# Performance work log

Measured on AMD Instinct MI355X. Metric: run time of the kernel, lower is better.

## Reference

```python
import jax
import jax.numpy as jnp
from jax import lax

D_MODEL = 1024
BATCH = 16
SEQ = 2048
DEPTH = 4

GRID_W = 64
CTX_LEN = 256
QBLK = 128
ROPE_THETA = 10000.0
EPS = 1e-6
NEG = -1e30
DH = 64
N_BRANCH = 4
BR_WIDTH = 8 * DH
H_A = 8
Q_LORA = 256
KV_LORA = 128
NOPE_A = 64
ROPE_A = 32
V_A = 64
H_B = 8
KV_B = 2
WINDOW = 128
H_C = 8
KH_MAX = 8
KW = 16
H_D = 8
KV_D = 2
D_FF = 256 * (-(-8 * D_MODEL // (3 * 256)))
MOD_CHUNKS = 6

IN_SPLITS = (
    ('a_cq', Q_LORA), ('a_ckv', KV_LORA), ('a_kr', ROPE_A),
    ('b_q', H_B * DH), ('b_k', KV_B * DH), ('b_v', KV_B * DH),
    ('c_q', H_C * DH), ('c_k', H_C * DH), ('c_v', H_C * DH),
    ('d_q', H_D * DH), ('d_k', KV_D * DH), ('d_v', KV_D * DH),
    ('gate', N_BRANCH * D_MODEL),
)
IN_COLS = sum(w for _, w in IN_SPLITS)


def rmsnorm(x, g):
    xf = x.astype(jnp.float32)
    y = xf * lax.rsqrt(jnp.mean(xf * xf, axis=-1, keepdims=True) + EPS)
    return (y * g.astype(jnp.float32)).astype(x.dtype)


def split_cols(p):
    out = {}
    off = 0
    for name, w in IN_SPLITS:
        out[name] = p[..., off:off + w]
        off += w
    return out


def heads(t, h):
    return t.reshape(t.shape[0], t.shape[1], h, t.shape[-1] // h)


def rope_1d(x, pos):
    d = x.shape[-1]
    inv = ROPE_THETA ** (-jnp.arange(d // 2, dtype=jnp.float32) * 2.0 / d)
    ang = pos.astype(jnp.float32)[:, None] * inv[None, :]
    cos = jnp.cos(ang)[:, None, :]
    sin = jnp.sin(ang)[:, None, :]
    xf = x.astype(jnp.float32)
    x1, x2 = xf[..., :d // 2], xf[..., d // 2:]
    return jnp.concatenate([x1 * cos - x2 * sin, x2 * cos + x1 * sin], axis=-1).astype(x.dtype)


def axial_rope(x, rows_pos, cols_pos):
    h = x.shape[-1] // 2
    return jnp.concatenate([rope_1d(x[..., :h], rows_pos), rope_1d(x[..., h:], cols_pos)], axis=-1)


def attend_dense(q, k, v, scale, sink=None):
    B, Tq, Hkv, G, dk = q.shape
    nb = Tq // QBLK
    qb = jnp.moveaxis(q.reshape(B, nb, QBLK, Hkv, G, dk), 1, 0)

    def block(qi):
        s = jnp.einsum('bqhgd,bkhd->bhgqk', qi, k, preferred_element_type=jnp.float32) * scale
        if sink is not None:
            sk = jnp.broadcast_to(sink.astype(jnp.float32)[None, :, :, None, None], s.shape[:-1] + (1,))
            p = jax.nn.softmax(jnp.concatenate([s, sk], axis=-1), axis=-1)[..., :-1]
        else:
            p = jax.nn.softmax(s, axis=-1)
        return jnp.einsum('bhgqk,bkhd->bqhgd', p.astype(v.dtype), v)

    o = lax.map(block, qb)
    return jnp.moveaxis(o, 0, 1).reshape(B, Tq, Hkv * G * v.shape[-1])


def attend_window(q, k, v, ck, cv, sink, scale):
    B, T, Hkv, G, d = q.shape
    L = ck.shape[1]
    nb = T // QBLK
    pad = ((0, 0), (QBLK, QBLK), (0, 0), (0, 0))

    def band(t):
        tp = jnp.pad(t, pad).reshape(B, nb + 2, QBLK, Hkv, t.shape[-1])
        tb = jnp.concatenate([tp[:, :-2], tp[:, 1:-1], tp[:, 2:]], axis=2)
        return jnp.moveaxis(tb, 1, 0)

    kb, vb = band(k), band(v)
    qb = jnp.moveaxis(q.reshape(B, nb, QBLK, Hkv, G, d), 1, 0)
    qi = jnp.arange(QBLK)[:, None] + QBLK
    kj = jnp.arange(3 * QBLK)[None, :]
    near = jnp.abs(qi - kj) <= WINDOW
    nloc = 3 * QBLK

    def block(args):
        n, qn, kn, vn = args
        kabs = n * QBLK - QBLK + kj
        valid = near & (kabs >= 0) & (kabs < T)
        s_loc = jnp.einsum('bqhgd,bkhd->bhgqk', qn, kn, preferred_element_type=jnp.float32) * scale
        s_loc = jnp.where(valid, s_loc, NEG)
        s_ctx = jnp.einsum('bqhgd,bkhd->bhgqk', qn, ck, preferred_element_type=jnp.float32) * scale
        s_snk = jnp.broadcast_to(sink.astype(jnp.float32)[None, :, :, None, None], s_loc.shape[:-1] + (1,))
        p = jax.nn.softmax(jnp.concatenate([s_loc, s_ctx, s_snk], axis=-1), axis=-1)
        p_loc = p[..., :nloc].astype(v.dtype)
        p_ctx = p[..., nloc:nloc + L].astype(v.dtype)
        return jnp.einsum('bhgqk,bkhd->bqhgd', p_loc, vn) + jnp.einsum('bhgqk,bkhd->bqhgd', p_ctx, cv)

    o = lax.map(block, (jnp.arange(nb), qb, kb, vb))
    return jnp.moveaxis(o, 0, 1).reshape(B, T, Hkv * G * d)


def attend_neighbourhood(q, k, v, ck, cv, rpb, scale):
    B, T, H, d = q.shape
    rows = T // GRID_W
    kh = min(KH_MAX, rows)
    nk = kh * GRID_W
    kg = k.reshape(B, rows, GRID_W, H, d)
    vg = v.reshape(B, rows, GRID_W, H, d)
    qg = jnp.moveaxis(q.reshape(B, rows, GRID_W, H, d), 1, 0)
    qc = jnp.arange(GRID_W)
    c0 = jnp.clip(qc - KW // 2, 0, GRID_W - KW)
    kc = jnp.arange(nk) % GRID_W
    kr_off = jnp.arange(nk) // GRID_W
    col_ok = (kc[None, :] >= c0[:, None]) & (kc[None, :] < c0[:, None] + KW)
    dc_idx = jnp.clip(kc[None, :] - qc[:, None], -(KW - 1), KW - 1) + (KW - 1)
    L = ck.shape[1]

    def row(args):
        r, qr = args
        r0 = jnp.clip(r - kh // 2, 0, rows - kh)
        kr = lax.dynamic_slice_in_dim(kg, r0, kh, axis=1).reshape(B, nk, H, d)
        vr = lax.dynamic_slice_in_dim(vg, r0, kh, axis=1).reshape(B, nk, H, d)
        dr_idx = jnp.clip(r0 + kr_off - r, -(KH_MAX - 1), KH_MAX - 1) + (KH_MAX - 1)
        bias = rpb[:, dr_idx[None, :], dc_idx].astype(jnp.float32)
        s_loc = jnp.einsum('bqhd,bkhd->bhqk', qr, kr, preferred_element_type=jnp.float32) * scale + bias
        s_loc = jnp.where(col_ok, s_loc, NEG)
        s_ctx = jnp.einsum('bqhd,bkhd->bhqk', qr, ck, preferred_element_type=jnp.float32) * scale
        p = jax.nn.softmax(jnp.concatenate([s_loc, s_ctx], axis=-1), axis=-1)
        p_loc = p[..., :nk].astype(v.dtype)
        p_ctx = p[..., nk:nk + L].astype(v.dtype)
        return jnp.einsum('bhqk,bkhd->bqhd', p_loc, vr) + jnp.einsum('bhqk,bkhd->bqhd', p_ctx, cv)

    o = lax.map(row, (jnp.arange(rows), qg))
    return jnp.moveaxis(o, 0, 1).reshape(B, T, H * d)


def gated_merge(gate_pre, branches, w_branch, w_out):
    o = jnp.stack(branches, axis=2)
    up = jnp.einsum('btnw,nwd->btnd', o, w_branch)
    g = jax.nn.sigmoid(gate_pre.reshape(up.shape))
    return jnp.sum(g * up, axis=2) @ w_out


def swiglu(u, w1, w2):
    a, b = jnp.split(u @ w1, 2, axis=-1)
    return (jax.nn.silu(a) * b) @ w2


def token_mixers(ux, uc, rows_pos, cols_pos, ctx_out, w_in, g_a_q, g_a_kv, w_a_uq, w_a_ukv,
                 sink_b, rpb_c, g_d_q, g_d_k, w_branch, w_out):
    B, T, _ = ux.shape
    L = uc.shape[1]
    px = split_cols(ux @ w_in)
    pc = split_cols(uc @ w_in)
    rope = lambda t: axial_rope(t, rows_pos, cols_pos)
    g_b = H_B // KV_B
    g_d = H_D // KV_D
    s_a = (NOPE_A + ROPE_A) ** -0.5
    s_h = DH ** -0.5

    def mla_q(p):
        return heads(rmsnorm(p['a_cq'], g_a_q) @ w_a_uq, H_A)

    def mla_kv(p, rotate):
        kv = heads(rmsnorm(p['a_ckv'], g_a_kv) @ w_a_ukv, H_A)
        kr = p['a_kr'][:, :, None, :]
        if rotate:
            kr = rope(kr)
        k = jnp.concatenate([kv[..., :NOPE_A], jnp.broadcast_to(kr, kv.shape[:-1] + (ROPE_A,))], axis=-1)
        return k, kv[..., NOPE_A:]

    qa = mla_q(px)
    qa = jnp.concatenate([qa[..., :NOPE_A], rope(qa[..., NOPE_A:])], axis=-1)
    ka, va = mla_kv(px, True)
    kca, vca = mla_kv(pc, False)
    oa = attend_dense(qa[:, :, :, None], jnp.concatenate([ka, kca], axis=1),
                      jnp.concatenate([va, vca], axis=1), s_a)

    qb = rope(heads(px['b_q'], H_B)).reshape(B, T, KV_B, g_b, DH)
    kb = rope(heads(px['b_k'], KV_B))
    vb = heads(px['b_v'], KV_B)
    kcb = heads(pc['b_k'], KV_B)
    vcb = heads(pc['b_v'], KV_B)
    sink = sink_b.reshape(KV_B, g_b)
    ob = attend_window(qb, kb, vb, kcb, vcb, sink, s_h)

    kcc = heads(pc['c_k'], H_C)
    vcc = heads(pc['c_v'], H_C)
    oc = attend_neighbourhood(heads(px['c_q'], H_C), heads(px['c_k'], H_C), heads(px['c_v'], H_C),
                              kcc, vcc, rpb_c, s_h)

    qd = rope(rmsnorm(heads(px['d_q'], H_D), g_d_q)).reshape(B, T, KV_D, g_d, DH)
    kd = rope(rmsnorm(heads(px['d_k'], KV_D), g_d_k))
    vd = heads(px['d_v'], KV_D)
    kcd = rmsnorm(heads(pc['d_k'], KV_D), g_d_k)
    vcd = heads(pc['d_v'], KV_D)
    od = attend_dense(qd, jnp.concatenate([kd, kcd], axis=1), jnp.concatenate([vd, vcd], axis=1), s_h)

    yx = gated_merge(px['gate'], (oa, ob, oc, od), w_branch, w_out)
    if not ctx_out:
        return yx, None

    oca = attend_dense(mla_q(pc)[:, :, :, None], kca, vca, s_a)
    ocb = attend_dense(heads(pc['b_q'], H_B).reshape(B, L, KV_B, g_b, DH), kcb, vcb, s_h, sink)
    occ = attend_dense(heads(pc['c_q'], H_C)[:, :, :, None], kcc, vcc, s_h)
    ocd = attend_dense(rmsnorm(heads(pc['d_q'], H_D), g_d_q).reshape(B, L, KV_D, g_d, DH), kcd, vcd, s_h)
    yc = gated_merge(pc['gate'], (oca, ocb, occ, ocd), w_branch, w_out)
    return yx, yc


def setup_inputs(seed: int = 0) -> dict:
    key = jax.random.key(seed)
    ks = jax.random.split(key, 23)
    f32 = jnp.float32

    def nrm(k, shape, std):
        return jax.random.normal(k, shape, f32) * std

    def gain(k, n):
        return 1.0 + 0.05 * jax.random.normal(k, (DEPTH, n), f32)

    L = DEPTH
    return {
        'x': nrm(ks[0], (BATCH, SEQ, D_MODEL), 1.0),
        'c': nrm(ks[1], (BATCH, D_MODEL), 1.0),
        'ctx': nrm(ks[2], (BATCH, CTX_LEN, D_MODEL), 1.0),
        'c_ctx': nrm(ks[3], (D_MODEL,), 1.0),
        'w_mod': nrm(ks[4], (L, D_MODEL, MOD_CHUNKS * D_MODEL), 0.5 * D_MODEL ** -0.5),
        'b_mod': nrm(ks[5], (L, MOD_CHUNKS * D_MODEL), 0.02),
        'g_pre_mix': gain(ks[6], D_MODEL),
        'g_post_mix': gain(ks[7], D_MODEL),
        'g_pre_ffn': gain(ks[8], D_MODEL),
        'g_post_ffn': gain(ks[9], D_MODEL),
        'w_in': nrm(ks[10], (L, D_MODEL, IN_COLS), D_MODEL ** -0.5),
        'g_a_q': gain(ks[11], Q_LORA),
        'g_a_kv': gain(ks[12], KV_LORA),
        'w_a_uq': nrm(ks[13], (L, Q_LORA, H_A * (NOPE_A + ROPE_A)), Q_LORA ** -0.5),
        'w_a_ukv': nrm(ks[14], (L, KV_LORA, H_A * (NOPE_A + V_A)), KV_LORA ** -0.5),
        'sink_b': nrm(ks[15], (L, H_B), 0.5),
        'rpb_c': nrm(ks[16], (L, H_C, 2 * KH_MAX - 1, 2 * KW - 1), 0.2),
        'g_d_q': gain(ks[17], DH),
        'g_d_k': gain(ks[18], DH),
        'w_branch': nrm(ks[19], (L, N_BRANCH, BR_WIDTH, D_MODEL), BR_WIDTH ** -0.5),
        'w_out': nrm(ks[20], (L, D_MODEL, D_MODEL), D_MODEL ** -0.5),
        'w_ffn_in': nrm(ks[21], (L, D_MODEL, 2 * D_FF), D_MODEL ** -0.5),
        'w_ffn_out': nrm(ks[22], (L, D_FF, D_MODEL), D_FF ** -0.5),
    }
# ... rest of the reference not shown
```

## Files before the change

kernel.hip:

```cpp
#include <hip/hip_runtime.h>
#include <hip/hip_cooperative_groups.h>
#include <cstdio>
#include <cstdint>
namespace cg = cooperative_groups;

typedef unsigned short bf16_t;
typedef short bf16x8 __attribute__((ext_vector_type(8)));
typedef short bf16x4 __attribute__((ext_vector_type(4)));
typedef float f32x4 __attribute__((ext_vector_type(4)));
typedef float f32x2 __attribute__((ext_vector_type(2)));
typedef unsigned u32x2 __attribute__((ext_vector_type(2)));
typedef unsigned u32x4 __attribute__((ext_vector_type(4)));
#define DEV __device__ __forceinline__

constexpr int DM = 1024, NBATCH = 16, SEQ = 2048, CTX = 256, DEPTH = 4;
constexpr int NCH = 2, BPC = NBATCH / NCH, LAT_C = BPC * SEQ, CTX_C = BPC * CTX, MC = LAT_C + CTX_C, MTOT = MC * NCH;
constexpr int INC = 7584, NPROJ = 3584, NWIN = 7680, PJLD = 2816, DFF = 2816, VTROWS = 1280;
#ifndef REP_G
#define REP_G 1
#endif
#ifndef REP_M
#define REP_M 1
#endif
#ifndef REP_A
// ... 83 lines not shown
        const unsigned char* cB = sB + cur * 16384 + (wn * NFT * 16 + fr) * 128;
#pragma unroll
        for (int ks = 0; ks < 2; ++ks) {
            const int ro = ks ? rofs1 : rofs0;
            bf16x8 af[4], wf[NFT];
#pragma unroll
            for (int tt = 0; tt < 4; ++tt) af[tt] = *(const bf16x8*)(cA + tt * 2048 + ro);
#pragma unroll
            for (int ft = 0; ft < NFT; ++ft) wf[ft] = *(const bf16x8*)(cB + ft * 2048 + ro);
#pragma unroll
            for (int ft = 0; ft < NFT; ++ft)
#pragma unroll
                for (int tt = 0; tt < 4; ++tt) acc[ft][tt] = SWAP ? mfma16(af[tt], wf[ft], acc[ft][tt]) : mfma16(wf[ft], af[tt], acc[ft][tt]);
        }
        __syncthreads();
    }
}

DEV bool tile_xcd(int q, int x, int nM, int nN, int& m, int& n) {
    const int j = q >> 5, w = q & 31;
    const int pp = (((j >> 1) * 8 + x) << 1) + (j & 1);
    const int npn = nN >> 2;
    if (pp >= (nM >> 3) * npn) return false;
    const int pm = pp / npn, pn = pp - pm * npn;
    m = pm * 8 + (w & 7); n = pn * 4 + (w >> 3);
    return true;
}
#define TILE_LOOP(nM, nN) const int x_ = bid & 7, spx_ = G >> 3; int mt, nt; for (int q_ = bid >> 3; tile_xcd(q_, x_, nM, nN, mt, nt); q_ += spx_)

DEV int srccol(int mapid, int n) {
    switch (mapid) {
    case 0:
        if (n < 2816) { const int rho = n & 255; n = (n & ~255) + ((rho >> 5) & 3) * 64 + (rho >> 7) * 32 + (rho & 31); }
        if (n < 384) return n;
        if (n < 896) return n - 384 + 416;
        if (n < 1024) return n - 896 + 928;
        if (n < 1536) return n - 1024 + 1184;
        if (n < 2048) return n - 1536 + 1696;
        if (n < 2560) return n - 2048 + 2720;
        if (n < 2688) return n - 2560 + 3232;
        if (n < 2720) return n - 2688 + 384;
        if (n < 2816) return -1;
        if (n < 2944) return n - 2816 + 1056;
        if (n < 3456) return n - 2944 + 2208;
        if (n < 3584) return n - 3456 + 3360;
        return n - 3584 + 3488;
    case 1: if (n < 512) return (n >> 6) * 96 + (n & 63); { const int q = n - 512; return (q >> 5) * 96 + 64 + (q & 31); }
    case 2: if (n < 512) return (n >> 6) * 128 + (n & 63); { const int q = n - 512; return (q >> 6) * 128 + 64 + (q & 63); }
    case 4: { const int pn = n >> 8, bj = (n >> 7) & 1, wc = (n >> 5) & 3, s = (n >> 4) & 1, f = n & 15; return s * DFF + pn * 128 + bj * 64 + wc * 16 + f; }
    default: return n;
    }
}
DEV void conv_tile(const float* __restrict__ src, int lds_, int K, bf16_t* __restrict__ dst, int n0, int k0, int mapid, const float* rowscale, float* st) {
    const int tid = ltid();
    {
        const int n = tid & 63, kk = tid >> 6; const int sc_ = srccol(mapid, n0 + n);
#pragma unroll
        for (int i = 0; i < 16; ++i) {
            const int k = kk * 16 + i;
            float v = sc_ >= 0 ? src[(size_t)(k0 + k) * lds_ + sc_] : 0.f;
            if (rowscale) v *= rowscale[k0 + k];
            st[k * 65 + n] = v;
        }
    }
    __syncthreads();
    {
        const int n = tid >> 2, kq = tid & 3; u32x4 w0, w1;
        const float* s = st + (kq * 16) * 65 + n;
        w0.x = pk_bf16(s[0 * 65], s[1 * 65]); w0.y = pk_bf16(s[2 * 65], s[3 * 65]); w0.z = pk_bf16(s[4 * 65], s[5 * 65]); w0.w = pk_bf16(s[6 * 65], s[7 * 65]);
        w1.x = pk_bf16(s[8 * 65], s[9 * 65]); w1.y = pk_bf16(s[10 * 65], s[11 * 65]); w1.z = pk_bf16(s[12 * 65], s[13 * 65]); w1.w = pk_bf16(s[14 * 65], s[15 * 65]);
        bf16_t* d = dst + (size_t)(n0 + n) * K + k0 + kq * 16;
        *(u32x4*)d = w0; *(u32x4*)(d + 8) = w1;
    }
    __syncthreads();
}
constexpr int CONV_TILES = 4880;
DEV void conv_job(const P& p, int layer, int t, float* st) {
    if (t < 1920) { conv_tile(p.w_in + (size_t)layer * DM * INC, INC, 1024, p.WinT, (t >> 4) * 64, (t & 15) * 64, 0, nullptr, st); return; }
    t -= 1920;
    if (t < 48) { conv_tile(p.w_a_uq + (size_t)layer * 256 * 768, 768, 256, p.WuqT, (t >> 2) * 64, (t & 3) * 64, 1, p.g_a_q + layer * 256, st); return; }
    t -= 48;
    if (t < 32) { conv_tile(p.w_a_ukv + (size_t)layer * 128 * 1024, 1024, 128, p.WukvT, (t >> 1) * 64, (t & 1) * 64, 2, p.g_a_kv + layer * 128, st); return; }
    t -= 32;
    if (t < 512) { const int n = t >> 7, r = t & 127; conv_tile(p.w_branch + ((size_t)layer * 4 + n) * 512 * 1024, 1024, 512, p.WbrT + (size_t)n * 1024 * 512, (r >> 3) * 64, (r & 7) * 64, 3, nullptr, st); return; }
    t -= 512;
    if (t < 256) { conv_tile(p.w_out + (size_t)layer * 1024 * 1024, 1024, 1024, p.WoutT, (t >> 4) * 64, (t & 15) * 64, 3, nullptr, st); return; }
    t -= 256;
    if (t < 1408) { conv_tile(p.w_ffn_in + (size_t)layer * 1024 * 2 * DFF, 2 * DFF, 1024, p.Wf1T, (t >> 4) * 64, (t & 15) * 64, 4, nullptr, st); return; }
    t -= 1408;
    { const int nt = t / 44, kt = t - nt * 44; conv_tile(p.w_ffn_out + (size_t)layer * DFF * 1024, 1024, DFF, p.Wf2T, nt * 64, kt * 64, 3, nullptr, st); }
}

DEV void mod_item(const P& p, int item, unsigned char* smraw) {
    const int tid = ltid(), lane = tid & 63, wid = uni(tid >> 6);
    float* sc = (float*)smraw;
    const int l = item / 96, cgp = item - l * 96;
    for (int i = tid; i < 17 * 1024; i += 256) {
        const int r = i >> 10, k = i & 1023; const float v = r < 16 ? p.c[r * 1024 + k] : p.c_ctx[k];
        sc[i] = v * frcp(1.f + fexp2(-v * LOG2E));
    }
    __syncthreads();
    float acc[17];
#pragma unroll
    for (int r = 0; r < 17; ++r) acc[r] = 0.f;
    const float* w = p.w_mod + ((size_t)l * 1024 + wid * 256) * 6144 + cgp * 64 + lane;
    for (int k = 0; k < 256; k += 4) {
        const float w0 = w[(size_t)k * 6144], w1 = w[(size_t)(k + 1) * 6144], w2 = w[(size_t)(k + 2) * 6144], w3 = w[(size_t)(k + 3) * 6144];
#pragma unroll
        for (int r = 0; r < 17; ++r) { const f32x4 s = *(const f32x4*)(sc + r * 1024 + wid * 256 + k); acc[r] += s[0] * w0 + s[1] * w1 + s[2] * w2 + s[3] * w3; }
    }
    __syncthreads();
    float* red = (float*)smraw;
#pragma unroll
    for (int r = 0; r < 17; ++r) red[(wid * 17 + r) * 64 + lane] = acc[r];
    __syncthreads();
    for (int i = tid; i < 17 * 64; i += 256) {
        const int r = i >> 6, ci = i & 63;
        const float v = red[(0 * 17 + r) * 64 + ci] + red[(1 * 17 + r) * 64 + ci] + red[(2 * 17 + r) * 64 + ci] + red[(3 * 17 + r) * 64 + ci] + p.b_mod[l * 6144 + cgp * 64 + ci];
        p.mod[((size_t)l * 17 + r) * 6144 + cgp * 64 + ci] = v;
    }
    __syncthreads();
}

DEV void r_phase(const P& p, int mode, int layer, int vb, int VG, int g_lo, int g_hi) {
    const int tid_ = ltid(), lane = tid_ & 63, wid = uni(tid_ >> 6);
    const int nw = VG * 4;
    for (int g = g_lo + vb * 4 + wid; g < g_hi; g += nw) {
        const int ch = g / MC, local = g - ch * MC;
        const float* hin; float* hout; const float* mod;
        if (local < LAT_C) {
            const int idx = ch * LAT_C + local; const int b = idx >> 11;
            hin = (mode == 0 ? p.x : p.out) + (size_t)idx * 1024; hout = p.out + (size_t)idx * 1024; mod = p.mod + ((size_t)layer * 17 + b) * 6144;
        } else {
            const int idx = ch * CTX_C + local - LAT_C;
            hin = (mode == 0 ? p.ctx : p.hc) + (size_t)idx * 1024; hout = p.hc + (size_t)idx * 1024; mod = p.mod + ((size_t)layer * 17 + 16) * 6144;
        }
        f32x4 h[4];
#pragma unroll
        for (int i = 0; i < 4; ++i) h[i] = *(const f32x4*)(hin + (i * 64 + lane) * 4);
        if (mode != 0) {
            f32x4 y[4]; float ss = 0.f;
#pragma unroll
            for (int i = 0; i < 4; ++i) {
                const u32x2 w = *(const u32x2*)((mode == 1 ? p.YC + (size_t)local * 1024 : p.U + (size_t)g * 1024) + (i * 64 + lane) * 4);
                y[i] = (f32x4){__uint_as_float(w.x << 16), __uint_as_float(w.x & 0xffff0000u), __uint_as_float(w.y << 16), __uint_as_float(w.y & 0xffff0000u)};
                ss += y[i][0] * y[i][0] + y[i][1] * y[i][1] + y[i][2] * y[i][2] + y[i][3] * y[i][3];
            }
            ss = wave_sum(ss);
            const float rs = rsqrtf(ss * (1.f / 1024.f) + 1e-6f);
            const float* gp = (mode == 1 ? p.g_post_mix : p.g_post_ffn) + layer * 1024;
            const float* ga = mod + (mode == 1 ? 2048 : 5120);
#pragma unroll
            for (int i = 0; i < 4; ++i) {
                const f32x4 gg = *(const f32x4*)(gp + (i * 64 + lane) * 4), aa = *(const f32x4*)(ga + (i * 64 + lane) * 4);
                h[i] = h[i] + aa * (y[i] * rs * gg);
            }
        }
#pragma unroll
        for (int i = 0; i < 4; ++i) *(f32x4*)(hout + (i * 64 + lane) * 4) = h[i];
        const int nl = (mode == 2) ? layer + 1 : layer;
        if (nl < DEPTH) {
            float ss = 0.f;
#pragma unroll
            for (int i = 0; i < 4; ++i) ss += h[i][0] * h[i][0] + h[i][1] * h[i][1] + h[i][2] * h[i][2] + h[i][3] * h[i][3];
            ss = wave_sum(ss);
            const float rs = rsqrtf(ss * (1.f / 1024.f) + 1e-6f);
            const float* gpre = (mode == 1 ? p.g_pre_ffn : p.g_pre_mix) + nl * 1024;
// ... 343 lines not shown
    for (int tt = 0; tt < 4; ++tt) {
        bf16_t* dst = p.MB + (size_t)(m0 + wm * 64 + tt * 16 + fr) * 1024 + n0 + wn * 32 + fq * 4;
        store4(dst, tot[0][tt]); store4(dst + 16, tot[1][tt]);
    }
}
DEV void store_tile_T(const f32x4 (&acc)[4][4], bf16_t* base, int ld, int row0, int col0) {
    const int tid_ = ltid(), lane = tid_ & 63, wid = uni(tid_ >> 6), wm = wid & 1, wn = wid >> 1, fr = lane & 15, fq = lane >> 4;
#pragma unroll
    for (int tt = 0; tt < 4; ++tt) {
        bf16_t* dst = base + (size_t)(row0 + wm * 64 + tt * 16 + fr) * ld + col0 + wn * 64 + fq * 4;
#pragma unroll
        for (int ft = 0; ft < 4; ++ft) store4(dst + ft * 16, acc[ft][tt]);
    }
}

namespace pg8 {
#define PG8_LAS __attribute__((address_space(3)))
constexpr int BM = 256, BK = 64, HALF = 128, HTB = HALF * BK * 2  , STAGE_BYTES = 8 * HTB, NXCD = 8, WGM = 8;

__host__ __device__ __forceinline__ int lds_byte(int r, int c) { const int st = (r >> 4) * 2 + (c >> 5), rr = r & 15, cc = c & 31, ob = rr * 64 + cc * 2; return st * 1024 + (ob ^ (((ob >> 9) & 1) << 5)); }
__host__ __device__ __forceinline__ void stage_rc(int b, int& R, int& C) { const int st = b / 1024, sb = b % 1024, swz = sb ^ (((sb >> 9) & 1) << 5); R = (st >> 1) * 16 + swz / 64; C = (st & 1) * 32 + (swz % 64) / 2; }
__host__ __device__ __forceinline__ int perm32(int rho) { const int n = rho >> 4, i = rho & 15; return 8 * (i >> 2) + 4 * n + (i & 3); }

struct Unit { int pm, pn; };
struct Gemm { const bf16_t* A; const bf16_t* Bt; int M, N, K; };

template <class Epi, class Sched, bool ALIGN_EPI = false, bool SP2 = false, bool SWAPMMA = false>
__device__ __forceinline__ void gemm_phase(PG8_LAS unsigned char* lds, const Gemm g, const Sched& S, const Epi& E) {
    int tid = threadIdx.x; asm volatile("" : "+v"(tid));
    const int wid = __builtin_amdgcn_readfirstlane(tid >> 6), lane = tid & 63, wr = wid >> 2, wc = wid & 3, fr = lane & 15, fq = lane >> 4;
    const int K = g.K, nt = K / BK;
    unsigned voffA[2], voffB[2];
#pragma unroll
    for (int i = 0; i < 2; ++i) { int R, C; stage_rc(tid * 16 + i * 8192, R, C); const int Rb = Epi::PERM ? ((R & ~31) + perm32(R & 31)) : R;
        voffA[i] = (unsigned)(R * K + C) * 2u; voffB[i] = (unsigned)(Rb * K + C) * 2u; }
    const size_t kstep = (size_t)(BK * 2);
    const size_t hstep = (size_t)HALF * K * 2;
    const size_t tstep = 2 * hstep;
    const unsigned ldsw = (unsigned)wid * 1024u;
    const int aoff = lds_byte(wr * 64 + fr, fq * 8), boff = lds_byte(wc * 32 + fr, fq * 8);
#define PG8_SA(b, h) (((b) * 2 + (h)) * HTB)
#define PG8_SB(b, h) ((4 + (b) * 2 + (h)) * HTB)
#define PG8_STAGE(bufoff, gbase, voff) do { _Pragma("unroll") for (int _i = 0; _i < 2; ++_i) \
        __builtin_amdgcn_global_load_lds((const unsigned*)((const char*)(gbase) + (voff)[_i]), (PG8_LAS unsigned*)(lds + (bufoff) + ldsw + _i * 8192), 16, 0, 0); } while (0)
#define PG8_LDA(dst, b, h) do { _Pragma("unroll") for (int m = 0; m < 4; ++m) _Pragma("unroll") for (int k = 0; k < 2; ++k) dst[m][k] = *(const PG8_LAS bf16x8*)(lds + PG8_SA(b, h) + aoff + m * 2048 + k * 1024); } while (0)
#define PG8_LDB(dst, b, h) do { _Pragma("unroll") for (int n = 0; n < 2; ++n) _Pragma("unroll") for (int k = 0; k < 2; ++k) dst[n][k] = *(const PG8_LAS bf16x8*)(lds + PG8_SB(b, h) + boff + n * 2048 + k * 1024); } while (0)
#define PG8_MMA(ai, bj, At, Bt) do { __builtin_amdgcn_s_setprio(1); _Pragma("unroll") for (int m = 0; m < 4; ++m) _Pragma("unroll") for (int n = 0; n < 2; ++n) _Pragma("unroll") for (int k = 0; k < 2; ++k) \
        acc[ai][bj][m][n] = SWAPMMA ? __builtin_amdgcn_mfma_f32_16x16x32_bf16(At[m][k], Bt[n][k], acc[ai][bj][m][n], 0, 0, 0) : __builtin_amdgcn_mfma_f32_16x16x32_bf16(Bt[n][k], At[m][k], acc[ai][bj][m][n], 0, 0, 0); __builtin_amdgcn_s_setprio(0); } while (0)
#define PG8_WAIT_V(n) asm volatile("s_waitcnt vmcnt(" #n ")" ::: "memory")
#define PG8_WAIT_L(n) asm volatile("s_waitcnt lgkmcnt(" #n ")" ::: "memory")
#define PG8_BAR __builtin_amdgcn_s_barrier()
#define PG8_SCHED __builtin_amdgcn_sched_barrier(0)
    Unit cur, nxt; int ui = 0;
    if (!S.next(0, cur)) return;
    f32x4 acc[2][2][4][2];
#pragma unroll
    for (int a = 0; a < 2; ++a)
#pragma unroll
        for (int b = 0; b < 2; ++b)
#pragma unroll
            for (int m = 0; m < 4; ++m)
#pragma unroll
                for (int n = 0; n < 2; ++n) acc[a][b][m][n] = (f32x4){0.f, 0.f, 0.f, 0.f};
    bf16x8 At[4][2], B0[2][2], B1[2][2];
    const char* cA = (const char*)g.A + (size_t)cur.pm * tstep; const char* cB = (const char*)g.Bt + (size_t)cur.pn * tstep;
    S.a_ready(cur);
    if constexpr (SP2) {
        PG8_STAGE(PG8_SB(0, 0), cB, voffB); PG8_STAGE(PG8_SB(0, 1), cB + hstep, voffB); PG8_STAGE(PG8_SA(0, 0), cA, voffA); PG8_STAGE(PG8_SA(0, 1), cA + hstep, voffA);
        if (wr == 1) PG8_BAR;
        PG8_WAIT_V(2); PG8_BAR;
        PG8_STAGE(PG8_SB(1, 0), cB + kstep, voffB); PG8_STAGE(PG8_SA(1, 0), cA + kstep, voffA); PG8_STAGE(PG8_SB(1, 1), cB + hstep + kstep, voffB);
        PG8_WAIT_V(6); PG8_BAR;
    } else {
        PG8_STAGE(PG8_SB(0, 0), cB, voffB); PG8_STAGE(PG8_SA(0, 0), cA, voffA); PG8_STAGE(PG8_SB(0, 1), cB + hstep, voffB); PG8_STAGE(PG8_SA(0, 1), cA + hstep, voffA);
        if (wr == 1) PG8_BAR;
        PG8_WAIT_V(4); PG8_BAR;
        PG8_STAGE(PG8_SB(1, 0), cB + kstep, voffB); PG8_STAGE(PG8_SA(1, 0), cA + kstep, voffA); PG8_STAGE(PG8_SB(1, 1), cB + hstep + kstep, voffB);
        PG8_WAIT_V(6); PG8_BAR;
    }
    for (;;) {
        const bool has_next = S.next(ui + 1, nxt);
        const char* nA = has_next ? (const char*)g.A + (size_t)nxt.pm * tstep : cA; const char* nB = has_next ? (const char*)g.Bt + (size_t)nxt.pn * tstep : cB;
        for (int t = 0; t < nt; t += 2) {
            const bool last = (t == nt - 2);
            const char* a1 = cA + (size_t)(t + 1) * kstep;
            const char* a2 = last ? nA : cA + (size_t)(t + 2) * kstep; const char* b2 = last ? nB : cB + (size_t)(t + 2) * kstep;
            const char* a3 = a2 + kstep; const char* b3 = b2 + kstep;
            if (last && has_next) S.a_ready(nxt);
            if constexpr (SP2) {
            PG8_LDB(B0, 0, 0); PG8_LDB(B1, 0, 1); PG8_SCHED; PG8_LDA(At, 0, 0); PG8_STAGE(PG8_SA(1, 1), a1 + hstep, voffA);
            PG8_WAIT_V(8); PG8_WAIT_L(0); PG8_BAR; PG8_MMA(0, 0, At, B0); PG8_MMA(0, 1, At, B1); PG8_BAR; PG8_SCHED;
            PG8_LDA(At, 0, 1); PG8_STAGE(PG8_SB(0, 0), b2, voffB); PG8_STAGE(PG8_SB(0, 1), b2 + hstep, voffB); PG8_STAGE(PG8_SA(0, 0), a2, voffA);
            PG8_WAIT_V(8); PG8_WAIT_L(0); PG8_BAR; PG8_MMA(1, 0, At, B0); PG8_MMA(1, 1, At, B1); PG8_BAR; PG8_SCHED;
            PG8_LDB(B0, 1, 0); PG8_LDB(B1, 1, 1); PG8_SCHED; PG8_LDA(At, 1, 0); PG8_STAGE(PG8_SA(0, 1), a2 + hstep, voffA);
            PG8_WAIT_V(8); PG8_WAIT_L(0); PG8_BAR; PG8_MMA(0, 0, At, B0); PG8_MMA(0, 1, At, B1); PG8_BAR; PG8_SCHED;
            PG8_LDA(At, 1, 1); PG8_STAGE(PG8_SB(1, 0), b3, voffB); PG8_STAGE(PG8_SB(1, 1), b3 + hstep, voffB); PG8_STAGE(PG8_SA(1, 0), a3, voffA);
            PG8_WAIT_V(8); PG8_WAIT_L(0); PG8_BAR; PG8_MMA(1, 0, At, B0); PG8_MMA(1, 1, At, B1); PG8_BAR; PG8_SCHED;
            } else {
            PG8_LDB(B0, 0, 0); PG8_SCHED; PG8_LDA(At, 0, 0); PG8_STAGE(PG8_SA(1, 1), a1 + hstep, voffA);
            PG8_WAIT_L(8); PG8_BAR; PG8_WAIT_L(0); PG8_MMA(0, 0, At, B0); PG8_BAR; PG8_SCHED;
            PG8_LDB(B1, 0, 1); PG8_STAGE(PG8_SB(0, 0), b2, voffB);
            PG8_BAR; PG8_WAIT_L(0); PG8_MMA(0, 1, At, B1); PG8_BAR;
            PG8_LDA(At, 0, 1); PG8_STAGE(PG8_SA(0, 0), a2, voffA);
            PG8_BAR; PG8_WAIT_L(0); PG8_MMA(1, 0, At, B0); PG8_BAR; PG8_SCHED;
            PG8_STAGE(PG8_SB(0, 1), b2 + hstep, voffB);
            PG8_WAIT_V(6); PG8_BAR; PG8_MMA(1, 1, At, B1); PG8_BAR;
            PG8_LDB(B0, 1, 0); PG8_SCHED; PG8_LDA(At, 1, 0); PG8_STAGE(PG8_SA(0, 1), a2 + hstep, voffA);
            PG8_WAIT_L(8); PG8_BAR; PG8_WAIT_L(0); PG8_MMA(0, 0, At, B0); PG8_BAR; PG8_SCHED;
            PG8_LDB(B1, 1, 1); PG8_STAGE(PG8_SB(1, 0), b3, voffB);
            PG8_BAR; PG8_WAIT_L(0); PG8_MMA(0, 1, At, B1); PG8_BAR;
            PG8_LDA(At, 1, 1); PG8_STAGE(PG8_SA(1, 0), a3, voffA);
            PG8_BAR; PG8_WAIT_L(0); PG8_MMA(1, 0, At, B0); PG8_BAR; PG8_SCHED;
            PG8_STAGE(PG8_SB(1, 1), b3 + hstep, voffB);
            PG8_WAIT_V(6); PG8_BAR; PG8_MMA(1, 1, At, B1); PG8_BAR;
            }
        }
        if constexpr (ALIGN_EPI) { if (wr == 0) PG8_BAR; }
        if constexpr (!Epi::AFTER_DRAIN) { E(acc, cur, wr, wc, fr, fq); S.done(cur); }
        if (!has_next) break;
#pragma unroll
        for (int a = 0; a < 2; ++a)
#pragma unroll
            for (int b = 0; b < 2; ++b)
#pragma unroll
                for (int m = 0; m < 4; ++m)
#pragma unroll
                    for (int n = 0; n < 2; ++n) acc[a][b][m][n] = (f32x4){0.f, 0.f, 0.f, 0.f};
        cur = nxt; cA = nA; cB = nB; ++ui;
        if constexpr (ALIGN_EPI) { if (wr == 1) PG8_BAR; }
    }
    PG8_WAIT_V(0);
    if constexpr (!ALIGN_EPI) { if (wr == 0) PG8_BAR; }
    PG8_BAR;
    if constexpr (Epi::AFTER_DRAIN) { E.fused(acc, cur, wr, wc, fr, fq, lds, wid, lane); S.done(cur); }
#undef PG8_SA
#undef PG8_SB
#undef PG8_STAGE
#undef PG8_LDA
#undef PG8_LDB
#undef PG8_MMA
#undef PG8_WAIT_V
#undef PG8_WAIT_L
#undef PG8_BAR
#undef PG8_SCHED
}
}

struct XSched {
    int nN, nunits, G, c;
    DEV bool next(int i, pg8::Unit& u) const {
        const int L = i * G + c; if (L >= nunits) return false;
        const int U = ((nunits & 7) == 0 && (G & 7) == 0) ? (L & 7) * (nunits >> 3) + (L >> 3) : L;
        u.pm = U / nN; u.pn = U - u.pm * nN; return true;
    }
    DEV void a_ready(const pg8::Unit&) const {}
    DEV void done(const pg8::Unit&) const {}
};
struct EpiStoreT {
    static constexpr bool PERM = false, AFTER_DRAIN = false;
    bf16_t* out; int ld; int row_off;
    DEV void operator()(const f32x4 (&acc)[2][2][4][2], const pg8::Unit& u, int wr, int wc, int fr, int fq) const {
#pragma unroll
        for (int ai = 0; ai < 2; ++ai)
#pragma unroll
            for (int m = 0; m < 4; ++m) {
                bf16_t* d = out + (size_t)(row_off + u.pm * 256 + ai * 128 + wr * 64 + m * 16 + fr) * ld + u.pn * 256 + wc * 32 + fq * 4;
#pragma unroll
                for (int bj = 0; bj < 2; ++bj)
#pragma unroll
                    for (int n = 0; n < 2; ++n) store4(d + bj * 128 + n * 16, acc[ai][bj][m][n]);
            }
    }
};
struct EpiSwiglu {
    static constexpr bool PERM = false, AFTER_DRAIN = false;
    bf16_t* act;
    DEV void operator()(const f32x4 (&acc)[2][2][4][2], const pg8::Unit& u, int wr, int wc, int fr, int fq) const {
#pragma unroll
        for (int ai = 0; ai < 2; ++ai)
#pragma unroll
            for (int m = 0; m < 4; ++m) {
                bf16_t* d = act + (size_t)(u.pm * 256 + ai * 128 + wr * 64 + m * 16 + fr) * DFF + u.pn * 128 + wc * 16 + fq * 4;
#pragma unroll
                for (int bj = 0; bj < 2; ++bj) {
                    const f32x4 a = acc[ai][bj][m][0], b = acc[ai][bj][m][1]; f32x4 r;
#pragma unroll
                    for (int j = 0; j < 4; ++j) r[j] = a[j] * frcp(1.f + fexp2(-a[j] * LOG2E)) * b[j];
                    store4(d + bj * 64, r);
                }
            }
    }
};
struct EpiVT {
    static constexpr bool PERM = false, AFTER_DRAIN = false;
    bf16_t* vt;
    DEV void operator()(const f32x4 (&acc)[2][2][4][2], const pg8::Unit& u, int wr, int wc, int fr, int fq) const {
#pragma unroll
        for (int bj = 0; bj < 2; ++bj)
#pragma unroll
            for (int n = 0; n < 2; ++n) {
                bf16_t* d = vt + (size_t)(u.pn * 256 + bj * 128 + wc * 32 + n * 16 + fr) * MC + u.pm * 256 + wr * 64 + fq * 8;
#pragma unroll
                for (int ai = 0; ai < 2; ++ai)
#pragma unroll
                    for (int m = 0; m < 4; ++m) store4(d + ai * 128 + (m >> 1) * 32 + (m & 1) * 4, acc[ai][bj][m][n]);
            }
    }
};
struct EpiGate {
    static constexpr bool PERM = false, AFTER_DRAIN = false;
    unsigned char* g8;
    DEV void operator()(const f32x4 (&acc)[2][2][4][2], const pg8::Unit& u, int wr, int wc, int fr, int fq) const {
#pragma unroll
        for (int ai = 0; ai < 2; ++ai)
#pragma unroll
            for (int m = 0; m < 4; ++m) {
                unsigned char* d = g8 + (size_t)(u.pm * 256 + ai * 128 + wr * 64 + m * 16 + fr) * 4096 + u.pn * 256 + wc * 32 + fq * 4;
#pragma unroll
                for (int bj = 0; bj < 2; ++bj)
#pragma unroll
                    for (int n = 0; n < 2; ++n) {
                        const f32x4 a = acc[ai][bj][m][n]; unsigned w = 0;
#pragma unroll
                        for (int j = 0; j < 4; ++j) { const float s = frcp(1.f + fexp2(-a[j] * LOG2E)); w |= ((unsigned)(s * 255.f + 0.5f)) << (8 * j); }
                        *(unsigned*)(d + bj * 128 + n * 16) = w;
                    }
            }
    }
};
struct EpiGemm1 {
    static constexpr bool PERM = false, AFTER_DRAIN = false;
    const P* pp; int layer;
    DEV void operator()(const f32x4 (&acc)[2][2][4][2], const pg8::Unit& u, int wr, int wc, int fr, int fq) const {
        const int slab = u.pn * 256 + wc * 64; const bool lat = u.pm * 256 < LAT_C;
        if (slab >= 2752) return;
#pragma unroll
        for (int ai = 0; ai < 2; ++ai)
#pragma unroll
            for (int m = 0; m < 4; ++m) {
                f32x4 v[4] = {acc[ai][0][m][0], acc[ai][0][m][1], acc[ai][1][m][0], acc[ai][1][m][1]};
                gemm1_row(v, u.pm * 256 + ai * 128 + wr * 64 + m * 16 + fr, slab, lat, *pp, layer, fq);
            }
    }
};

#define LAS __attribute__((address_space(3)))
#define XB_TMO      128
#define XB_XCNT(j)  (256  + 64 * (j))
#define XB_XSUB(j)  (1280 + 64 * (j))
#define XB_XGEN(j)  (2304 + 64 * (j))
#define XB_TOP      3328
#define XB_TOPGEN   3392
#define XCD_BAR_WORDS 3456
#define XB_SPIN_CAP (1u << 18)

__device__ __forceinline__ unsigned xb_ld(unsigned* p)              { return __hip_atomic_load(p, __ATOMIC_RELAXED, __HIP_MEMORY_SCOPE_AGENT); }
__device__ __forceinline__ unsigned xb_add(unsigned* p, unsigned v) { return __hip_atomic_fetch_add(p, v, __ATOMIC_RELAXED, __HIP_MEMORY_SCOPE_AGENT); }
__device__ __forceinline__ unsigned xb_xcc_id() { return (unsigned)__builtin_amdgcn_s_getreg((3 << 11) | 20) & 0xFu; }
#define XB_SPIN(cond, bar) do { unsigned _sp = 0; while (cond) { __builtin_amdgcn_s_sleep(1); \
    if ((++_sp & 255u) == 0u) { if (xb_ld(&(bar)[XB_TMO])) break; if (_sp > XB_SPIN_CAP) { atomicAdd(&(bar)[XB_TMO], 1u); break; } } } } while (0)

struct XcdBarrier {
    unsigned* bar; unsigned x;
    volatile LAS unsigned* st;
};

__device__ __forceinline__ XcdBarrier xcd_barrier_post(unsigned* bar, volatile LAS unsigned* st) {
    XcdBarrier b; b.bar = bar; b.x = xb_xcc_id(); b.st = st;
    if (threadIdx.x == 0) (void)xb_add(&bar[XB_XCNT(b.x)], 1u);
    return b;
}
__device__ __forceinline__ void xcd_barrier_complete(unsigned* bar, unsigned x, unsigned& nloc, unsigned& nx) {
    const unsigned G = gridDim.x * gridDim.y * gridDim.z;
    unsigned sum, cnt, mine, sp = 0u;
    for (;;) {
        sum = 0u; cnt = 0u; mine = 0u;
#pragma unroll
        for (unsigned j = 0; j < 16; ++j) { const unsigned c = xb_ld(&bar[XB_XCNT(j)]); sum += c; cnt += (c > 0u) ? 1u : 0u; mine = (j == x) ? c : mine; }
        if (sum == G) break;
        __builtin_amdgcn_s_sleep(1);
        if ((++sp & 255u) == 0u) { if (xb_ld(&bar[XB_TMO])) break; if (sp > XB_SPIN_CAP) { atomicAdd(&bar[XB_TMO], 1u); break; } }
    }
    nloc = mine > 0u ? mine : 1u; nx = cnt > 0u ? cnt : 1u;
}

__device__ __forceinline__ void xcd_barrier(const XcdBarrier& b) {
    asm volatile("s_waitcnt vmcnt(0)" ::: "memory");
    __syncthreads();
    if (threadIdx.x == 0) {
        unsigned* bar = b.bar;
        __builtin_amdgcn_s_waitcnt(0);
        unsigned nloc = b.st[0], nx = b.st[1];
        if (nloc == 0u) { xcd_barrier_complete(bar, b.x, nloc, nx); b.st[0] = nloc; b.st[1] = nx; }
        const unsigned old = xb_add(&bar[XB_XSUB(b.x)], 1u);
        const unsigned gen = old / nloc;
        if (old + 1u == (gen + 1u) * nloc) {
            __builtin_amdgcn_fence(__ATOMIC_RELEASE, "agent");
            asm volatile("s_waitcnt vmcnt(0)" ::: "memory");
            const unsigned og = xb_add(&bar[XB_TOP], 1u);
            const unsigned tg = og / nx;
            if (og + 1u == (tg + 1u) * nx) xb_add(&bar[XB_TOPGEN], 1u);
            else XB_SPIN(xb_ld(&bar[XB_TOPGEN]) == tg, bar);
            __builtin_amdgcn_fence(__ATOMIC_ACQUIRE, "agent");
            xb_add(&bar[XB_XGEN(b.x)], 1u);
            asm volatile("s_waitcnt vmcnt(0)" ::: "memory");
        } else {
            XB_SPIN(xb_ld(&bar[XB_XGEN(b.x)]) == gen, bar);
            __builtin_amdgcn_fence(__ATOMIC_ACQUIRE, "agent");
            asm volatile("s_waitcnt vmcnt(0)" ::: "memory");
        }
    }
    __syncthreads();
}

typedef const __attribute__((address_space(4))) P* PP;
#define FRESH_P PP q_ = pp0; asm volatile("" : "+s"(q_)); const P& p = *(const P*)q_;
#define FRESH_BG int bidL = bid, GL = G; asm volatile("" : "+s"(bidL), "+s"(GL));
constexpr int DYN_LDS = 2 * SMEM_BYTES + 64;
__global__ void __launch_bounds__(512, 2) mega(P pv_) {
    cg::grid_group grid = cg::this_grid();
    PP pp0 = (PP)__builtin_amdgcn_kernarg_segment_ptr();
    extern __shared__ __attribute__((aligned(16))) unsigned char lds_dyn[];
    const int half = __builtin_amdgcn_readfirstlane((int)threadIdx.x >> 8);
    unsigned char* smraw = lds_dyn + half * SMEM_BYTES;
    bf16_t* sm = (bf16_t*)smraw;
    PG8_LAS unsigned char* ldsL = (PG8_LAS unsigned char*)lds_dyn;
    const int bid = blockIdx.x, G = gridDim.x, vb = bid * 2 + half, VG = G * 2, tid = threadIdx.x & 255;
    {
        FRESH_P
        volatile LAS unsigned* xst = (volatile LAS unsigned*)(ldsL + 2 * SMEM_BYTES);
        if (threadIdx.x == 0) { xst[0] = 0u; xst[1] = 0u; }
        __syncthreads();
        const XcdBarrier xb0 = xcd_barrier_post(p.barw, xst);
        if (threadIdx.x == 0) xst[2] = xb0.x;
        __syncthreads();
    }
#define GBAR() do { FRESH_P XcdBarrier b_; b_.bar = p.barw; b_.st = (volatile LAS unsigned*)(ldsL + 2 * SMEM_BYTES); b_.x = b_.st[2]; xcd_barrier(b_); } while (0)

    { FRESH_P
    for (int i = vb * 256 + tid; i < 64 * 16 + 64 * 8; i += VG * 256) {
        if (i < 1024) { const int pos = i >> 4, k = i & 15; const float inv = fexp2(-(float)k * (13.287712379549449f / 16.f)); const float a = (float)pos * inv; p.rt16[i] = (f32x2){__cosf(a), __sinf(a)}; }
        else { const int q = i - 1024; const int pos = q >> 3, k = q & 7; const float inv = fexp2(-(float)k * (13.287712379549449f / 8.f)); const float a = (float)pos * inv; p.rt8[q] = (f32x2){__cosf(a), __sinf(a)}; }
    }
    for (int t = vb; t < 384 + CONV_TILES; t += VG) { if (t < 384) mod_item(p, t, smraw); else conv_job(p, 0, t - 384, (float*)smraw); }
    }
    GBAR();
    { FRESH_P r_phase(p, 0, 0, vb, VG, 0, MTOT); }
    GBAR();

    for (int layer = 0; layer < DEPTH; ++layer) {
        for (int ch = 0; ch < NCH; ++ch) {
            { FRESH_P FRESH_BG
              const bf16_t* A = p.U + (size_t)ch * MC * 1024;
              { pg8::Gemm g{A, p.WinT, MC, 2816, 1024}; XSched S{11, 792, GL, bidL}; EpiGemm1 E{&p, layer};
                pg8::gemm_phase<EpiGemm1, XSched, true, true, false>(ldsL, g, S, E); }
              { pg8::Gemm g{A, p.WinT + (size_t)2816 * 1024, MC, 768, 1024}; XSched S{3, 216, GL, (bidL + GL - (792 % GL)) % GL}; EpiVT E{p.VT};
                pg8::gemm_phase<EpiVT, XSched, true, true, true>(ldsL, g, S, E); }
              { pg8::Gemm g{A, p.WinT + (size_t)NPROJ * 1024, MC, 4096, 1024}; XSched S{16, 1152, GL, (bidL + GL - (1008 % GL)) % GL}; EpiGate E{p.G};
                pg8::gemm_phase<EpiGate, XSched, true, true, false>(ldsL, g, S, E); }
            }
            GBAR();
            { FRESH_P for (int t = vb; t < 1024 + 1024 + 2016 + 384; t += VG) {
                if (t < 1024) attn_item<2>(p, layer, t, false, smraw);
                else if (t < 2048) attn_item<1>(p, layer, t - 1024, false, smraw);
                else if (t < 4064) { const int q = t - 2048; stage2_tile(p, q / 14, q % 14, smraw); }
                else if (t < 4192) attn_item<1>(p, layer, t - 4064, true, smraw);
                else if (t < 4320) attn_item<2>(p, layer, t - 4192, true, smraw);
                else attn_item<3>(p, layer, t - 4320, true, smraw);
            } }
            GBAR();
            { FRESH_P for (int t = vb; t < 1024 + 1024 + 128; t += VG) {
                if (t < 1024) attn_item<0>(p, layer, t, false, smraw);
                else if (t < 2048) attn_item<3>(p, layer, t - 1024, false, smraw);
                else attn_item<0>(p, layer, t - 2048, true, smraw);
            } }
            GBAR();
            { FRESH_P for (int t = vb; t < 144 * 16; t += VG) merge_tile(p, ch, t >> 4, t & 15, sm); }
            GBAR();
            { FRESH_P FRESH_BG pg8::Gemm g{p.MB, p.WoutT, MC, 1024, 1024}; XSched S{4, 288, GL, bidL}; EpiStoreT E{p.YC, 1024, 0};
              pg8::gemm_phase<EpiStoreT, XSched, true, true, false>(ldsL, g, S, E); }
            GBAR();
            { FRESH_P r_phase(p, 1, layer, vb, VG, ch * MC, (ch + 1) * MC); }
            GBAR();
        }
        { FRESH_P FRESH_BG pg8::Gemm g{p.U, p.Wf1T, MTOT, 2 * DFF, 1024}; XSched S{22, 3168, GL, bidL}; EpiSwiglu E{p.ACT};
          pg8::gemm_phase<EpiSwiglu, XSched, true, true, false>(ldsL, g, S, E); }
        GBAR();
        { FRESH_P FRESH_BG pg8::Gemm g{p.ACT, p.Wf2T, MTOT, 1024, DFF}; XSched S{4, 576, GL, bidL}; EpiStoreT E{p.U, 1024, 0};
          pg8::gemm_phase<EpiStoreT, XSched, true, true, false>(ldsL, g, S, E); }
        GBAR();
        { FRESH_P r_phase(p, 2, layer, vb, VG, 0, MTOT);
          if (layer + 1 < DEPTH) { for (int t = vb; t < CONV_TILES; t += VG) conv_job(p, layer + 1, t, (float*)smraw); } }
        GBAR();
    }
}

extern "C" void kernel_launch(void* const* d_in, const int* in_sizes, int n_in, void* d_out, int out_size, void* d_ws, size_t ws_size, hipStream_t stream) {
    static int grid_blocks = 0;
    if (!grid_blocks) {
        int dev = 0, cus = 0, per_cu = 0;
        (void)hipGetDevice(&dev);
        (void)hipDeviceGetAttribute(&cus, hipDeviceAttributeMultiprocessorCount, dev);
        if (hipFuncSetAttribute((const void*)mega, hipFuncAttributeMaxDynamicSharedMemorySize, DYN_LDS) != hipSuccess) fprintf(stderr, "hipFuncSetAttribute failed\n");
        (void)hipOccupancyMaxActiveBlocksPerMultiprocessor(&per_cu, mega, 512, DYN_LDS);
        grid_blocks = cus;
    }
    P p{};
    const float** f = (const float**)&p;
    for (int i = 0; i < 23; ++i) f[i] = (const float*)d_in[i];
    p.out = (float*)d_out;
    unsigned char* w = (unsigned char*)d_ws; size_t off = 0;
    auto take = [&](size_t bytes) { void* r = w + off; off += (bytes + 255) & ~(size_t)255; return r; };
    p.WinT = (bf16_t*)take((size_t)NWIN * 1024 * 2);
    p.WuqT = (bf16_t*)take((size_t)768 * 256 * 2);
    p.WukvT = (bf16_t*)take((size_t)1024 * 128 * 2);
    p.WbrT = (bf16_t*)take((size_t)4 * 1024 * 512 * 2);
    p.WoutT = (bf16_t*)take((size_t)1024 * 1024 * 2);
    p.Wf1T = (bf16_t*)take((size_t)2 * DFF * 1024 * 2);
    p.Wf2T = (bf16_t*)take((size_t)1024 * DFF * 2);
    p.mod = (float*)take((size_t)DEPTH * 17 * 6144 * 4);
    p.rt16 = (f32x2*)take(64 * 16 * 8);
    p.rt8 = (f32x2*)take(64 * 8 * 8);
    p.hc = (float*)take((size_t)NBATCH * CTX * 1024 * 4);
    p.U = (bf16_t*)take((size_t)MTOT * 1024 * 2);
    p.G = (unsigned char*)take((size_t)MC * 4096);
    p.barw = (unsigned*)take((size_t)XCD_BAR_WORDS * 4);
    unsigned char* R = (unsigned char*)take(0);
    p.PJ = (bf16_t*)take((size_t)MC * PJLD * 2);
    p.QA = (bf16_t*)take((size_t)MC * 768 * 2);
    p.KN = (bf16_t*)take((size_t)MC * 512 * 2);
    p.VT = (bf16_t*)take((size_t)VTROWS * MC * 2);
    p.O = (bf16_t*)take((size_t)MC * 2048 * 2);
    p.YC = p.O;
    p.MB = p.PJ;
    p.ACT = (bf16_t*)R;
    if (off > ws_size) { fprintf(stderr, "workspace too small: need %zu have %zu\n", off, ws_size); return; }
    (void)hipMemsetAsync(p.barw, 0, (size_t)XCD_BAR_WORDS * 4, stream);
    void* args[] = {&p};
    hipError_t e = hipLaunchCooperativeKernel((void*)mega, dim3(grid_blocks), dim3(512), args, DYN_LDS, stream);
    if (e != hipSuccess) fprintf(stderr, "cooperative launch failed: %s (grid %d)\n", hipGetErrorString(e), grid_blocks);
}
```

Measured before the change: 11.81 ms.

## Replace branch merge tiles with one K-concatenated GEMM applying gates mid-accumulation

New measurement: 11.22 ms. -5.0%, faster.

```diff
diff --git a/kernel.hip b/kernel.hip
--- a/kernel.hip
+++ b/kernel.hip
@@ -189,7 +189,7 @@
     t -= 48;
     if (t < 32) { conv_tile(p.w_a_ukv + (size_t)layer * 128 * 1024, 1024, 128, p.WukvT, (t >> 1) * 64, (t & 1) * 64, 2, p.g_a_kv + layer * 128, st); return; }
     t -= 32;
-    if (t < 512) { const int n = t >> 7, r = t & 127; conv_tile(p.w_branch + ((size_t)layer * 4 + n) * 512 * 1024, 1024, 512, p.WbrT + (size_t)n * 1024 * 512, (r >> 3) * 64, (r & 7) * 64, 3, nullptr, st); return; }
+    if (t < 512) { conv_tile(p.w_branch + (size_t)layer * 4 * 512 * 1024, 1024, 2048, p.WbrT, (t >> 5) * 64, (t & 31) * 64, 3, nullptr, st); return; }
     t -= 512;
     if (t < 256) { conv_tile(p.w_out + (size_t)layer * 1024 * 1024, 1024, 1024, p.WoutT, (t >> 4) * 64, (t & 15) * 64, 3, nullptr, st); return; }
     t -= 256;
@@ -699,6 +699,7 @@
         const bool has_next = S.next(ui + 1, nxt);
         const char* nA = has_next ? (const char*)g.A + (size_t)nxt.pm * tstep : cA; const char* nB = has_next ? (const char*)g.Bt + (size_t)nxt.pn * tstep : cB;
         for (int t = 0; t < nt; t += 2) {
+            if constexpr (Epi::HAS_MID) { if (t != 0 && (t & 7) == 0) { E.mid(acc, cur, t >> 3, wid, lane); asm volatile("s_waitcnt vmcnt(0)" ::: "memory"); } }
             const bool last = (t == nt - 2);
             const char* a1 = cA + (size_t)(t + 1) * kstep;
             const char* a2 = last ? nA : cA + (size_t)(t + 2) * kstep; const char* b2 = last ? nB : cB + (size_t)(t + 2) * kstep;
@@ -774,7 +775,7 @@
     DEV void done(const pg8::Unit&) const {}
 };
 struct EpiStoreT {
-    static constexpr bool PERM = false, AFTER_DRAIN = false;
+    static constexpr bool PERM = false, AFTER_DRAIN = false, HAS_MID = false;
     bf16_t* out; int ld; int row_off;
     DEV void operator()(const f32x4 (&acc)[2][2][4][2], const pg8::Unit& u, int wr, int wc, int fr, int fq) const {
 #pragma unroll
@@ -790,7 +791,7 @@
     }
 };
 struct EpiSwiglu {
-    static constexpr bool PERM = false, AFTER_DRAIN = false;
+    static constexpr bool PERM = false, AFTER_DRAIN = false, HAS_MID = false;
     bf16_t* act;
     DEV void operator()(const f32x4 (&acc)[2][2][4][2], const pg8::Unit& u, int wr, int wc, int fr, int fq) const {
 #pragma unroll
@@ -809,7 +810,7 @@
     }
 };
 struct EpiVT {
-    static constexpr bool PERM = false, AFTER_DRAIN = false;
+    static constexpr bool PERM = false, AFTER_DRAIN = false, HAS_MID = false;
     bf16_t* vt;
     DEV void operator()(const f32x4 (&acc)[2][2][4][2], const pg8::Unit& u, int wr, int wc, int fr, int fq) const {
 #pragma unroll
@@ -824,29 +825,72 @@
             }
     }
 };
+DEV size_t gate_index(int pm, int pn4, int wave, int r8, int lane) { return ((((size_t)pm * 16 + pn4) * 8 + wave) * 8 + r8) * 64 + lane; }
 struct EpiGate {
-    static constexpr bool PERM = false, AFTER_DRAIN = false;
-    unsigned char* g8;
+    static constexpr bool PERM = false, AFTER_DRAIN = false, HAS_MID = false;
+    u32x4* g8;
     DEV void operator()(const f32x4 (&acc)[2][2][4][2], const pg8::Unit& u, int wr, int wc, int fr, int fq) const {
+        const int lane = fq * 16 + fr, wave = wr * 4 + wc;
 #pragma unroll
         for (int ai = 0; ai < 2; ++ai)
 #pragma unroll
             for (int m = 0; m < 4; ++m) {
-                unsigned char* d = g8 + (size_t)(u.pm * 256 + ai * 128 + wr * 64 + m * 16 + fr) * 4096 + u.pn * 256 + wc * 32 + fq * 4;
+                u32x4 w;
 #pragma unroll
                 for (int bj = 0; bj < 2; ++bj)
 #pragma unroll
                     for (int n = 0; n < 2; ++n) {
-                        const f32x4 a = acc[ai][bj][m][n]; unsigned w = 0;
-#pragma unroll
-                        for (int j = 0; j < 4; ++j) { const float s = frcp(1.f + fexp2(-a[j] * LOG2E)); w |= ((unsigned)(s * 255.f + 0.5f)) << (8 * j); }
-                        *(unsigned*)(d + bj * 128 + n * 16) = w;
+                        const f32x4 a = acc[ai][bj][m][n]; unsigned x = 0;
+#pragma unroll
+                        for (int j = 0; j < 4; ++j) { const float s = frcp(1.f + fexp2(-a[j] * LOG2E)); x |= max(1u, (unsigned)(s * 255.f + 0.5f)) << (8 * j); }
+                        w[bj * 2 + n] = x;
+                    }
+                g8[gate_index(u.pm, u.pn, wave, ai * 4 + m, lane)] = w;
+            }
+    }
+};
+struct EpiMerge {
+    static constexpr bool PERM = false, AFTER_DRAIN = false, HAS_MID = true;
+    bf16_t* out; const u32x4* g8;
+    DEV void mid(f32x4 (&acc)[2][2][4][2], const pg8::Unit& u, int n, int wave, int lane) const {
+#pragma unroll
+        for (int ai = 0; ai < 2; ++ai)
+#pragma unroll
+            for (int m = 0; m < 4; ++m) {
+                const u32x4 a = g8[gate_index(u.pm, (n - 1) * 4 + u.pn, wave, ai * 4 + m, lane)], b = g8[gate_index(u.pm, n * 4 + u.pn, wave, ai * 4 + m, lane)];
+#pragma unroll
+                for (int bj = 0; bj < 2; ++bj)
+#pragma unroll
+                    for (int nn = 0; nn < 2; ++nn) {
+                        const unsigned x = a[bj * 2 + nn], y = b[bj * 2 + nn]; f32x4 r;
+#pragma unroll
+                        for (int j = 0; j < 4; ++j) r[j] = (float)((x >> (8 * j)) & 255u) * frcp((float)((y >> (8 * j)) & 255u));
+                        acc[ai][bj][m][nn] = acc[ai][bj][m][nn] * r;
+                    }
+            }
+    }
+    DEV void operator()(const f32x4 (&acc)[2][2][4][2], const pg8::Unit& u, int wr, int wc, int fr, int fq) const {
+        const int lane = fq * 16 + fr, wave = wr * 4 + wc;
+#pragma unroll
+        for (int ai = 0; ai < 2; ++ai)
+#pragma unroll
+            for (int m = 0; m < 4; ++m) {
+                const u32x4 a = g8[gate_index(u.pm, 12 + u.pn, wave, ai * 4 + m, lane)];
+                bf16_t* d = out + (size_t)(u.pm * 256 + ai * 128 + wr * 64 + m * 16 + fr) * 1024 + u.pn * 256 + wc * 32 + fq * 4;
+#pragma unroll
+                for (int bj = 0; bj < 2; ++bj)
+#pragma unroll
+                    for (int nn = 0; nn < 2; ++nn) {
+                        const unsigned x = a[bj * 2 + nn]; f32x4 r;
+#pragma unroll
+                        for (int j = 0; j < 4; ++j) r[j] = (float)((x >> (8 * j)) & 255u) * (1.f / 255.f);
+                        store4(d + bj * 128 + nn * 16, acc[ai][bj][m][nn] * r);
                     }
             }
     }
 };
 struct EpiGemm1 {
-    static constexpr bool PERM = false, AFTER_DRAIN = false;
+    static constexpr bool PERM = false, AFTER_DRAIN = false, HAS_MID = false;
     const P* pp; int layer;
     DEV void operator()(const f32x4 (&acc)[2][2][4][2], const pg8::Unit& u, int wr, int wc, int fr, int fq) const {
         const int slab = u.pn * 256 + wc * 64; const bool lat = u.pm * 256 < LAT_C;
@@ -973,7 +1017,7 @@
                 pg8::gemm_phase<EpiGemm1, XSched, true, true, false>(ldsL, g, S, E); }
               { pg8::Gemm g{A, p.WinT + (size_t)2816 * 1024, MC, 768, 1024}; XSched S{3, 216, GL, (bidL + GL - (792 % GL)) % GL}; EpiVT E{p.VT};
                 pg8::gemm_phase<EpiVT, XSched, true, true, true>(ldsL, g, S, E); }
-              { pg8::Gemm g{A, p.WinT + (size_t)NPROJ * 1024, MC, 4096, 1024}; XSched S{16, 1152, GL, (bidL + GL - (1008 % GL)) % GL}; EpiGate E{p.G};
+              { pg8::Gemm g{A, p.WinT + (size_t)NPROJ * 1024, MC, 4096, 1024}; XSched S{16, 1152, GL, (bidL + GL - (1008 % GL)) % GL}; EpiGate E{(u32x4*)p.G};
                 pg8::gemm_phase<EpiGate, XSched, true, true, false>(ldsL, g, S, E); }
             }
             GBAR();
@@ -992,7 +1036,8 @@
                 else attn_item<0>(p, layer, t - 2048, true, smraw);
             } }
             GBAR();
-            { FRESH_P for (int t = vb; t < 144 * 16; t += VG) merge_tile(p, ch, t >> 4, t & 15, sm); }
+            { FRESH_P FRESH_BG pg8::Gemm g{p.O, p.WbrT, MC, 1024, 2048}; XSched S{4, 288, GL, bidL}; EpiMerge E{p.MB, (const u32x4*)p.G};
+              pg8::gemm_phase<EpiMerge, XSched, true, true, false>(ldsL, g, S, E); }
             GBAR();
             { FRESH_P FRESH_BG pg8::Gemm g{p.MB, p.WoutT, MC, 1024, 1024}; XSched S{4, 288, GL, bidL}; EpiStoreT E{p.YC, 1024, 0};
               pg8::gemm_phase<EpiStoreT, XSched, true, true, false>(ldsL, g, S, E); }
```
